# Performance work log

Measured on AMD Instinct MI355X. Metric: run time of the kernel, lower is better.

Reference implementation:

```python
import math
import jax, jax.numpy as jnp
from jax import lax


D_MODEL = 1024
BATCH = 4
SEQ = 8192
DEPTH = 4

N_MIXERS = 2
N_A = (DEPTH + 1) // 2
N_B = DEPTH // 2
A_HEADS = 16
A_QK_DIM = 64
A_V_DIM = 64
A_KV_RANK = 256
IDX_HEADS = 8
IDX_DIM = 64
TOPK_MAX = 256
A_SPLITS = [A_HEADS * A_QK_DIM,
            A_HEADS * A_QK_DIM + A_KV_RANK,
            A_HEADS * A_QK_DIM + A_KV_RANK + IDX_HEADS * IDX_DIM,
            A_HEADS * A_QK_DIM + A_KV_RANK + IDX_HEADS * IDX_DIM + IDX_DIM]
A_IN = A_SPLITS[-1] + IDX_HEADS
B_HEADS = 8
B_HEAD_DIM = 64
B_QK = 2 * B_HEADS * B_HEAD_DIM
B_IN = 3 * B_QK
REL_BUCKETS = 32
REL_MAX_DIST = 128
BIAS_HEADS = A_HEADS
D_FF = 4 * D_MODEL
Q_BLOCK = 128
LN_EPS = 1e-5
NEG = -1e30
DN_ALPHA = (2 * DEPTH) ** 0.25
DN_BETA = (8 * DEPTH) ** -0.25


def _layer_norm(x, g, b):
    xf = x.astype(jnp.float32)
    mu = jnp.mean(xf, -1, keepdims=True)
    var = jnp.mean(jnp.square(xf - mu), -1, keepdims=True)
    return ((xf - mu) * lax.rsqrt(var + LN_EPS)).astype(x.dtype) * g + b


def _rms_norm(x, g):
    xf = x.astype(jnp.float32)
    return (xf * lax.rsqrt(jnp.mean(xf * xf, -1, keepdims=True) + LN_EPS)).astype(x.dtype) * g


def _rel_bucket(dist):
    n = jnp.maximum(dist, 0)
    max_exact = REL_BUCKETS // 2
    nf = jnp.maximum(n, 1).astype(jnp.float32)
    large = max_exact + (jnp.log(nf / max_exact) / math.log(REL_MAX_DIST / max_exact)
                         * (REL_BUCKETS - max_exact)).astype(jnp.int32)
    large = jnp.minimum(large, REL_BUCKETS - 1)
    return jnp.where(n < max_exact, n, large)


def _to_blocks(a):
    B, S = a.shape[:2]
    return jnp.moveaxis(a.reshape(B, S // Q_BLOCK, Q_BLOCK, *a.shape[2:]), 1, 0)


def _from_blocks(a):
    nb, B, Q = a.shape[:3]
    return jnp.moveaxis(a, 0, 1).reshape(B, nb * Q, *a.shape[3:])


def _dsa_mixer(h, w_in, kv_norm, w_uk, w_uv, w_o, rel_bias):
    B, S, _ = h.shape
    topk = min(TOPK_MAX, S // 4)
    proj = h @ w_in
    q, ckv, iq, ik, iw = jnp.split(proj, A_SPLITS, axis=-1)
    q = q.reshape(B, S, A_HEADS, A_QK_DIM)
    ckv = _rms_norm(ckv, kv_norm)
    iq = iq.reshape(B, S, IDX_HEADS, IDX_DIM)
    iw = iw * (IDX_HEADS ** -0.5 * IDX_DIM ** -0.5)
    pos = jnp.arange(S, dtype=jnp.int32)

    def block(args):
        qb, iqb, iwb, tpos = args
        idx_logits = jnp.einsum('bqhd,bsd->bhqs', iqb, ik).astype(jnp.float32)
        score = jnp.einsum('bhqs,bqh->bqs', jax.nn.relu(idx_logits), iwb.astype(jnp.float32))
        causal = pos[None, :] <= tpos[:, None]
        score = jnp.where(causal[None], score, -jnp.inf)
        _, sel = lax.top_k(score, topk)
        valid = sel <= tpos[None, :, None]
        kv_sel = jax.vmap(lambda cb, ib: cb[ib])(ckv, sel)
        q_lat = jnp.einsum('bqhd,hdr->bqhr', qb, w_uk) * (A_QK_DIM ** -0.5)
        logits = jnp.einsum('bqhr,bqkr->bhqk', q_lat, kv_sel).astype(jnp.float32)
        bias = rel_bias[_rel_bucket(tpos[None, :, None] - sel)]
        logits = logits + jnp.transpose(bias, (0, 3, 1, 2))
        logits = jnp.where(valid[:, None], logits, NEG)
        p = jax.nn.softmax(logits, axis=-1).astype(h.dtype)
        o_lat = jnp.einsum('bhqk,bqkr->bqhr', p, kv_sel)
        return jnp.einsum('bqhr,hrd->bqhd', o_lat, w_uv)

    o = lax.map(block, (_to_blocks(q), _to_blocks(iq), _to_blocks(iw),
                        pos.reshape(S // Q_BLOCK, Q_BLOCK)))
    o = _from_blocks(o)
    return o.reshape(B, S, A_HEADS * A_V_DIM) @ w_o


def _diff_mixer(h, w_in, lam, subln_g, w_o, rel_bias, layer_idx):
    B, S, _ = h.shape
    lam_init = 0.8 - 0.6 * math.exp(-0.3 * layer_idx)
    proj = h @ w_in
    q, k, v = jnp.split(proj, 3, axis=-1)
    q = q.reshape(B, S, B_HEADS, 2, B_HEAD_DIM) * (B_HEAD_DIM ** -0.5)
    k = k.reshape(B, S, B_HEADS, 2, B_HEAD_DIM)
    v = v.reshape(B, S, B_HEADS, 2 * B_HEAD_DIM)
    lam_f = lam.astype(jnp.float32)
    lam_full = (jnp.exp(jnp.sum(lam_f[0] * lam_f[1])) - jnp.exp(jnp.sum(lam_f[2] * lam_f[3]))
                + lam_init)
    pos = jnp.arange(S, dtype=jnp.int32)

    def block(args):
        qb, tpos = args
        logits = jnp.einsum('bqhmd,bshmd->bhmqs', qb, k).astype(jnp.float32)
        bias = rel_bias[_rel_bucket(tpos[:, None] - pos[None, :])]
        bias = jnp.transpose(bias.reshape(Q_BLOCK, S, B_HEADS, 2), (2, 3, 0, 1))
        causal = pos[None, :] <= tpos[:, None]
        logits = jnp.where(causal, logits + bias, NEG)
        p = jax.nn.softmax(logits, axis=-1)
        a = p[:, :, 0] - lam_full * p[:, :, 1]
        return jnp.einsum('bhqs,bshe->bqhe', a.astype(h.dtype), v)

    o = _from_blocks(lax.map(block, (_to_blocks(q), pos.reshape(S // Q_BLOCK, Q_BLOCK))))
    o = _rms_norm(o, subln_g) * (1.0 - lam_init)
    return o.reshape(B, S, B_HEADS * 2 * B_HEAD_DIM) @ w_o


def _sqrelu_mlp(h, w1, w2):
    return jnp.square(jax.nn.relu(h @ w1)) @ w2


def setup_inputs(seed: int = 0) -> dict:
    key = jax.random.key(seed)
    ks = jax.random.split(key, 20)
    nrm = lambda k, shape, s: jax.random.normal(k, shape, jnp.float32) * s
    D = D_MODEL
    b_w_in = nrm(ks[10], (N_B, D, B_IN), D ** -0.5)
    b_w_in = b_w_in.at[..., 2 * B_QK:].multiply(DN_BETA)
    return {
        'x': nrm(ks[0], (BATCH, SEQ, D), 1.0),
        'c': nrm(ks[1], (BATCH, D), 1.0),
        'rel_bias': nrm(ks[2], (REL_BUCKETS, BIAS_HEADS), 0.5),
        'ada_w': nrm(ks[3], (DEPTH, D, 6 * D), 0.1 * D ** -0.5),
        'ada_b': nrm(ks[4], (DEPTH, 6 * D), 0.01),
        'ln_g': 1.0 + nrm(ks[5], (DEPTH, 2, D), 0.02),
        'ln_b': nrm(ks[6], (DEPTH, 2, D), 0.02),
        'a_w_in': nrm(ks[7], (N_A, D, A_IN), D ** -0.5),
        'a_kv_norm': 1.0 + nrm(ks[8], (N_A, A_KV_RANK), 0.02),
        'a_w_uk': nrm(ks[9], (N_A, A_HEADS, A_QK_DIM, A_KV_RANK), A_KV_RANK ** -0.5),
        'a_w_uv': nrm(ks[11], (N_A, A_HEADS, A_KV_RANK, A_V_DIM), DN_BETA * A_KV_RANK ** -0.5),
        'a_w_o': nrm(ks[12], (N_A, A_HEADS * A_V_DIM, D), DN_BETA * (A_HEADS * A_V_DIM) ** -0.5),
        'b_w_in': b_w_in,
        'b_lambda': nrm(ks[13], (N_B, 4, B_HEAD_DIM), 0.1),
        'b_subln': 1.0 + nrm(ks[14], (N_B, 2 * B_HEAD_DIM), 0.02),
        'b_w_o': nrm(ks[15], (N_B, B_QK, D), DN_BETA * B_QK ** -0.5),
        'mlp_w1': nrm(ks[16], (DEPTH, D, D_FF), D ** -0.5),
        'mlp_w2': nrm(ks[17], (DEPTH, D_FF, D), DN_BETA * D_FF ** -0.5),
    }


def reference(x, c, rel_bias, ada_w, ada_b, ln_g, ln_b,
              a_w_in, a_kv_norm, a_w_uk, a_w_uv, a_w_o,
              b_w_in, b_lambda, b_subln, b_w_o,
              mlp_w1, mlp_w2):
    mod = jnp.einsum('bd,lde->lbe', jax.nn.silu(c), ada_w) + ada_b[:, None]
    for i in range(DEPTH):
        sh_t, sc_t, g_t, sh_c, sc_c, g_c = [m[:, None] for m in jnp.split(mod[i], 6, axis=-1)]
        h = x * (1.0 + sc_t) + sh_t
        j = i // N_MIXERS
        if i % N_MIXERS == 0:
            y = _dsa_mixer(h, a_w_in[j], a_kv_norm[j], a_w_uk[j], a_w_uv[j], a_w_o[j], rel_bias)
        else:
            y = _diff_mixer(h, b_w_in[j], b_lambda[j], b_subln[j], b_w_o[j], rel_bias, i)
        x = _layer_norm(DN_ALPHA * x + (1.0 + g_t) * y, ln_g[i, 0], ln_b[i, 0])
        h = x * (1.0 + sc_c) + sh_c
        y = _sqrelu_mlp(h, mlp_w1[i], mlp_w2[i])
        x = _layer_norm(DN_ALPHA * x + (1.0 + g_c) * y, ln_g[i, 1], ln_b[i, 1])
    return x
```

## Files before the change

kernel.hip:

```cpp
#include <hip/hip_runtime.h>
#include <hip/hip_cooperative_groups.h>
#include <stdint.h>
#include <stdio.h>
namespace cg = cooperative_groups;

typedef unsigned short u16;
typedef short bf16x8 __attribute__((ext_vector_type(8)));
typedef short s16x4 __attribute__((ext_vector_type(4)));
typedef float f32x16 __attribute__((ext_vector_type(16)));
typedef float f32x4 __attribute__((ext_vector_type(4)));
typedef float f32x2 __attribute__((ext_vector_type(2)));
typedef __bf16 bf16x2_t __attribute__((ext_vector_type(2)));
typedef unsigned u32x4 __attribute__((ext_vector_type(4)));
typedef unsigned u32x2 __attribute__((ext_vector_type(2)));
typedef __attribute__((address_space(3))) s16x4* lds_s16x4_ptr;

#define DI __device__ __forceinline__
#ifndef PROBE_DUP
#define PROBE_DUP 0
#endif

constexpr int D = 1024, NBATCH = 4, S = 8192, T = NBATCH * S;
constexpr int A_INP = 1920;
constexpr float DN_ALPHA = 1.6817928305074292f;
constexpr float LOG2E = 1.4426950408889634f;
constexpr float LN_EPS = 1e-5f;
constexpr float NEGF = -1e30f;
constexpr int TOPK = 256;
constexpr int CAP = 704;
constexpr int LDS_BYTES = 72 * 1024;

constexpr size_t MB = 1024 * 1024;
constexpr size_t W_AIN = 0;
constexpr size_t W_UK = W_AIN + (size_t)2 * 1920 * 1024 * 2;
constexpr size_t W_UV = W_UK + (size_t)2 * 16 * 256 * 64 * 2;
constexpr size_t W_AO = W_UV + (size_t)2 * 16 * 256 * 64 * 2;
constexpr size_t W_BIN = W_AO + (size_t)2 * 1024 * 1024 * 2;
constexpr size_t W_BO = W_BIN + (size_t)2 * 3072 * 1024 * 2;
constexpr size_t W_W1 = W_BO + (size_t)2 * 1024 * 1024 * 2;
constexpr size_t W_W2 = W_W1 + (size_t)4 * 4096 * 1024 * 2;
constexpr size_t WS_MOD = W_W2 + (size_t)4 * 4096 * 1024 * 2;
constexpr size_t WS_H = WS_MOD + 1 * MB;
constexpr size_t WS_BIG = WS_H + 64 * MB;
constexpr size_t WS_BAR = WS_BIG + 256 * MB;
constexpr size_t B_Q = 0;
constexpr size_t B_IQ = 64 * MB;
constexpr size_t B_IK = 96 * MB;
constexpr size_t B_IW = 100 * MB;
constexpr size_t B_CKVRAW = 104 * MB;
constexpr size_t B_CKVN = 136 * MB;
constexpr size_t B_SEL = 152 * MB;
constexpr size_t B_K = 64 * MB;
constexpr size_t B_VT = 128 * MB;
constexpr size_t B_O = 192 * MB;

struct Params {
  const float *x, *c, *rel_bias, *ada_w, *ada_b, *ln_g, *ln_b, *a_w_in, *a_kv_norm, *a_w_uk, *a_w_uv, *a_w_o, *b_w_in,
      *b_lambda, *b_subln, *b_w_o, *mlp_w1, *mlp_w2;
  float* out;
  char* ws;
};

DI int opq_tid() {
  int t = threadIdx.x;
  asm volatile("" : "+v"(t));
  return t;
}
DI unsigned pk2(float lo, float hi) {
  f32x2 v = {lo, hi};
  bf16x2_t b = __builtin_convertvector(v, bf16x2_t);
  return __builtin_bit_cast(unsigned, b);
}
DI u16 f2bf(float x) { return (u16)(pk2(x, 0.f) & 0xffffu); }
DI float wave_sum(float v) {
#pragma unroll
  for (int o = 32; o >= 1; o >>= 1) v += __shfl_xor(v, o);
  return v;
}
DI f32x16 mfma32(bf16x8 a, bf16x8 b, f32x16 c) { return __builtin_amdgcn_mfma_f32_32x32x16_bf16(a, b, c, 0, 0, 0); }
DI f32x4 mfma16(bf16x8 a, bf16x8 b, f32x4 c) { return __builtin_amdgcn_mfma_f32_16x16x32_bf16(a, b, c, 0, 0, 0); }
DI int pi_row(int r) { return (r & ~12) | ((r & 4) << 1) | ((r & 8) >> 1); }

DI int rel_bucket(int n) {
  if (n < 16) return n;
  float nf = (float)n;
  int large = 16 + (int)(logf(nf / 16.f) / 2.0794415416798357f * 16.f);
  return large < 31 ? large : 31;
}

DI void tconv_phase(const float* __restrict__ src, u16* __restrict__ dst, int batch, int R, int C, int Cpad, char* smem,
                    int bid, int nb) {
  float* tile = (float*)smem;
  const int tid = opq_tid();
  const int tr = R / 64, tc = Cpad / 64;
  const int ntiles = batch * tr * tc;
  for (int it = bid; it < ntiles; it += nb) {
    const int bi = it / (tr * tc);
    const int rem = it - bi * (tr * tc);
    const int ri = rem / tc, ci = rem - ri * tc;
    const float* s = src + (size_t)bi * R * C;
    u16* d = dst + (size_t)bi * Cpad * R;
    __syncthreads();
#pragma unroll
    for (int k = 0; k < 4; k++) {
      const int r = (tid >> 4) + 16 * k;
      const int cl = (tid & 15) * 4;
      const int cc = ci * 64 + cl;
      f32x4 v = {0.f, 0.f, 0.f, 0.f};
      if (cc < C) v = *(const f32x4*)(s + (size_t)(ri * 64 + r) * C + cc);
      tile[r * 65 + cl + 0] = v[0];
      tile[r * 65 + cl + 1] = v[1];
      tile[r * 65 + cl + 2] = v[2];
      tile[r * 65 + cl + 3] = v[3];
    }
    __syncthreads();
#pragma unroll
    for (int k = 0; k < 2; k++) {
      const int cl = (tid >> 3) + 32 * k;
      const int r8 = (tid & 7) * 8;
      u32x4 o;
      o[0] = pk2(tile[(r8 + 0) * 65 + cl], tile[(r8 + 1) * 65 + cl]);
      o[1] = pk2(tile[(r8 + 2) * 65 + cl], tile[(r8 + 3) * 65 + cl]);
      o[2] = pk2(tile[(r8 + 4) * 65 + cl], tile[(r8 + 5) * 65 + cl]);
      o[3] = pk2(tile[(r8 + 6) * 65 + cl], tile[(r8 + 7) * 65 + cl]);
      *(u32x4*)(d + (size_t)(ci * 64 + cl) * R + ri * 64 + r8) = o;
    }
  }
}

DI void mod_phase(const Params& p, float* mod, char* smem, int bid, int nb) {
  float* sc = (float*)smem;
  float* red = sc + 4096;
  const int tid = opq_tid(), lane = tid & 63, w = __builtin_amdgcn_readfirstlane(tid >> 6);
  __syncthreads();
  for (int i = tid; i < 4096; i += 256) {
    float v = p.c[i];
    sc[i] = v / (1.f + expf(-v));
  }
  __syncthreads();
  for (int it = bid; it < 4 * 384; it += nb) {
    const int l = it / 384, e0 = (it - l * 384) * 16;
    const int ds = lane >> 4, ec = lane & 15;
    const float* wp = p.ada_w + ((size_t)l * 1024 + w * 256 + ds) * 6144 + e0 + ec;
    float a0 = 0, a1 = 0, a2 = 0, a3 = 0;
#pragma unroll 16
    for (int d = 0; d < 64; d++) {
      float wv = wp[(size_t)(4 * d) * 6144];
      int dd = w * 256 + 4 * d + ds;
      a0 += sc[dd] * wv;
// ... 40 lines not shown
    o[3] = pk2(v1[2], v1[3]);
    *(u32x4*)(h + e) = o;
  }
}

DI void ln_phase(float* z, const float* __restrict__ g, const float* __restrict__ bt, const float* modn, int sh_off,
                 u16* __restrict__ h, int bid, int nb) {
  const int tid = opq_tid(), lane = tid & 63, w = __builtin_amdgcn_readfirstlane(tid >> 6);
  for (int row = bid * 4 + w; row < T; row += nb * 4) {
    f32x4* zp = (f32x4*)(z + (size_t)row * 1024);
    f32x4 v[4];
#pragma unroll
    for (int c = 0; c < 4; c++) v[c] = zp[c * 64 + lane];
    float s = 0;
#pragma unroll
    for (int c = 0; c < 4; c++) s += v[c][0] + v[c][1] + v[c][2] + v[c][3];
    const float mu = wave_sum(s) * (1.f / 1024.f);
    float q = 0;
#pragma unroll
    for (int c = 0; c < 4; c++) {
      v[c] = v[c] - mu;
      q += v[c][0] * v[c][0] + v[c][1] * v[c][1] + v[c][2] * v[c][2] + v[c][3] * v[c][3];
    }
    const float rstd = rsqrtf(wave_sum(q) * (1.f / 1024.f) + LN_EPS);
    const int b = row >> 13;
#pragma unroll
    for (int c = 0; c < 4; c++) {
      const int d = c * 256 + lane * 4;
      f32x4 y = v[c] * rstd * *(const f32x4*)(g + d) + *(const f32x4*)(bt + d);
      zp[c * 64 + lane] = y;
      if (modn) {
        const float* m = modn + (size_t)b * 6144 + sh_off;
        f32x4 hv = y * (1.f + *(const f32x4*)(m + 1024 + d)) + *(const f32x4*)(m + d);
        u32x2 o;
        o[0] = pk2(hv[0], hv[1]);
        o[1] = pk2(hv[2], hv[3]);
        *(u32x2*)(h + (size_t)row * 1024 + d) = o;
      }
    }
  }
}

enum { EPI_AIN = 0, EPI_BIN = 1, EPI_RES = 2, EPI_SQRELU = 3 };
struct EpiArgs {
  u16 *o0, *o1, *o2;
  float *f0, *f1;
  const float* xin;
  const float* g;
};

template <int EPI>
DI void gemm_phase(const u16* __restrict__ A, const u16* __restrict__ Bt, int M, int N, int K, const EpiArgs& ea,
                   char* smem, int bid, int nb) {
  constexpr int MI = 4, BM = 64 * MI;
  u16* As = (u16*)smem;
  u16* Bs = As + BM * 72;
  const int tid = opq_tid(), lane = tid & 63, w = __builtin_amdgcn_readfirstlane(tid >> 6), wm = w >> 1, wn = w & 1, l31 = lane & 31, lh = lane >> 5;
  const int ntn = N / 128, ntm = M / BM, nt = ntn * ntm, nk = K / 64;
  const int lr = tid >> 3, lc = (tid & 7) * 8;
  const int xcd = bid & 7, nbx = nb >> 3, cntx = (ntm >> 3) * ntn;
  (void)nt;
  for (int sq = bid >> 3; sq < cntx; sq += nbx) {
    const int tmx = sq / ntn, tn = sq - tmx * ntn;
    const int tm = tmx * 8 + xcd;
    const int m0 = tm * BM, n0 = tn * 128;
    f32x16 acc[MI][2];
#pragma unroll
    for (int i = 0; i < MI; i++)
#pragma unroll
      for (int j = 0; j < 2; j++)
#pragma unroll
        for (int r = 0; r < 16; r++) acc[i][j][r] = 0.f;
    u32x4 ra[2 * MI], rb[4];
    const u16* ap = A + (size_t)(m0 + lr) * K + lc;
    const u16* bp = Bt + (size_t)(n0 + lr) * K + lc;
#pragma unroll
    for (int i = 0; i < 2 * MI; i++) ra[i] = *(const u32x4*)(ap + (size_t)i * 32 * K);
#pragma unroll
    for (int i = 0; i < 4; i++) rb[i] = *(const u32x4*)(bp + (size_t)i * 32 * K);
    __syncthreads();
#pragma unroll
    for (int i = 0; i < 2 * MI; i++) *(u32x4*)&As[(lr + 32 * i) * 72 + lc] = ra[i];
#pragma unroll
    for (int i = 0; i < 4; i++) *(u32x4*)&Bs[(lr + 32 * i) * 72 + lc] = rb[i];
    __syncthreads();
    for (int kt = 0; kt < nk; kt++) {
      if (kt + 1 < nk) {
#pragma unroll
        for (int i = 0; i < 2 * MI; i++) ra[i] = *(const u32x4*)(ap + (size_t)i * 32 * K + (kt + 1) * 64);
#pragma unroll
        for (int i = 0; i < 4; i++) rb[i] = *(const u32x4*)(bp + (size_t)i * 32 * K + (kt + 1) * 64);
      }
#pragma unroll
      for (int ks = 0; ks < 4; ks++) {
        bf16x8 af[MI], b0, b1;
#pragma unroll
        for (int i = 0; i < MI; i++) af[i] = *(const bf16x8*)&As[(wm * 32 * MI + 32 * i + l31) * 72 + ks * 16 + lh * 8];
        b0 = *(const bf16x8*)&Bs[(wn * 64 + l31) * 72 + ks * 16 + lh * 8];
        b1 = *(const bf16x8*)&Bs[(wn * 64 + 32 + l31) * 72 + ks * 16 + lh * 8];
#pragma unroll
        for (int i = 0; i < MI; i++) {
          acc[i][0] = mfma32(b0, af[i], acc[i][0]);
          acc[i][1] = mfma32(b1, af[i], acc[i][1]);
        }
      }
      __syncthreads();
      if (kt + 1 < nk) {
#pragma unroll
        for (int i = 0; i < 2 * MI; i++) *(u32x4*)&As[(lr + 32 * i) * 72 + lc] = ra[i];
#pragma unroll
        for (int i = 0; i < 4; i++) *(u32x4*)&Bs[(lr + 32 * i) * 72 + lc] = rb[i];
        __syncthreads();
      }
    }
    const int bidx = m0 >> 13;
#pragma unroll
    for (int i = 0; i < MI; i++) {
      const int row = m0 + wm * 32 * MI + 32 * i + l31;
#pragma unroll
      for (int j = 0; j < 2; j++) {
#pragma unroll
        for (int r4 = 0; r4 < 4; r4++) {
          const int col = n0 + wn * 64 + 32 * j + 8 * r4 + 4 * lh;
          float v[4];
#pragma unroll
          for (int q = 0; q < 4; q++) v[q] = acc[i][j][4 * r4 + q];
          if (EPI == EPI_AIN) {
            if (col < 1024) {
              u32x2 o;
              o[0] = pk2(v[0], v[1]);
              o[1] = pk2(v[2], v[3]);
              *(u32x2*)(ea.o0 + (size_t)row * 1024 + col) = o;
            } else if (col < 1280) {
              *(f32x4*)(ea.f0 + (size_t)row * 256 + (col - 1024)) = (f32x4){v[0], v[1], v[2], v[3]};
            } else if (col < 1792) {
              u32x2 o;
              o[0] = pk2(v[0], v[1]);
              o[1] = pk2(v[2], v[3]);
              *(u32x2*)(ea.o1 + (size_t)row * 512 + (col - 1280)) = o;
            } else if (col < 1856) {
              const int d = col - 1792;
              const int sidx = row & 8191;
              const size_t off = (size_t)(row >> 13) * S * 64 +
                                 ((size_t)((sidx >> 5) * 4 + (d >> 4)) * 64 + 32 * ((d >> 3) & 1) + (sidx & 31)) * 8 + (d & 7);
              u32x2 o;
              o[0] = pk2(v[0], v[1]);
              o[1] = pk2(v[2], v[3]);
              *(u32x2*)(ea.o2 + off) = o;
            } else if (col < 1864) {
              const float sc = 0.044194173824159216f;
              *(f32x4*)(ea.f1 + (size_t)row * 8 + (col - 1856)) = (f32x4){v[0] * sc, v[1] * sc, v[2] * sc, v[3] * sc};
            }
          } else if (EPI == EPI_BIN) {
            if (col < 1024) {
              const float sc = 0.125f * LOG2E;
              u32x2 o;
              o[0] = pk2(v[0] * sc, v[1] * sc);
              o[1] = pk2(v[2] * sc, v[3] * sc);
              *(u32x2*)(ea.o0 + (size_t)row * 1024 + col) = o;
            } else if (col < 2048) {
              u32x2 o;
              o[0] = pk2(v[0], v[1]);
              o[1] = pk2(v[2], v[3]);
              *(u32x2*)(ea.o1 + (size_t)row * 1024 + (col - 1024)) = o;
// ... 403 lines not shown
          const bf16x8 a = (bf16x8){lo[0], lo[1], lo[2], lo[3], hi[0], hi[1], hi[2], hi[3]};
          O[rt] = mfma16(a, pB, O[rt]);
          if ((rt & 3) == 3) asm volatile("" ::: "memory");
        }
        __builtin_amdgcn_wave_barrier();
        if (ch == 7) {
          float lt = l_run;
          lt += __shfl_xor(lt, 16);
          lt += __shfl_xor(lt, 32);
          const float inv = 1.f / lt;
#pragma unroll
          for (int rt = 0; rt < 16; rt++) {
            u32x2 ov;
            ov[0] = pk2(O[rt][0] * inv, O[rt][1] * inv);
            ov[1] = pk2(O[rt][2] * inv, O[rt][3] * inv);
            *(u32x2*)(ql + ((size_t)qloc * 16 + l15) * 256 + rt * 16 + 4 * g) = ov;
          }
        }
        idx_c = idx_n;
        idx_n = idx_nn;
      }
    }
    __syncthreads();
    for (int hh = 0; hh < 4; hh++) {
      const int h = 4 * w + hh;
      bf16x8 bo[8];
#pragma unroll
      for (int ks = 0; ks < 8; ks++) bo[ks] = *(const bf16x8*)(ql + ((size_t)l15 * 16 + h) * 256 + ks * 32 + g * 8);
#pragma unroll
      for (int et = 0; et < 4; et++) {
        f32x4 acc = {0.f, 0.f, 0.f, 0.f};
#pragma unroll
        for (int ks = 0; ks < 8; ks++) {
          bf16x8 a = *(const bf16x8*)(wuv + ((size_t)h * 64 + et * 16 + l15) * 256 + ks * 32 + g * 8);
          acc = mfma16(a, bo[ks], acc);
        }
        u32x2 ov;
        ov[0] = pk2(acc[0], acc[1]);
        ov[1] = pk2(acc[2], acc[3]);
        *(u32x2*)(o + (tb + t0 + l15) * 1024 + h * 64 + et * 16 + 4 * g) = ov;
      }
    }
    __syncthreads();
  }
}

DI void diffattn_phase(const u16* __restrict__ q, const u16* __restrict__ k, const u16* __restrict__ vT,
                       u16* __restrict__ o, const float* __restrict__ rel_bias, const float* __restrict__ lam,
                       const float* __restrict__ subln, int layer_idx, char* smem, int bid, int nb) {
  constexpr int KS = 136, VS = 72;
  u16* Ks = (u16*)smem;
  u16* Vs = Ks + 64 * KS;
  float* exch = (float*)smem;
  float* btab = (float*)(smem + 36 * 1024);
  int* lut = (int*)(smem + 36 * 1024 + 1040);
  float* misc = (float*)(smem + 36 * 1024 + 1040 + 512);
  const int tid = opq_tid(), lane = tid & 63, w = __builtin_amdgcn_readfirstlane(tid >> 6), l31 = lane & 31, lh = lane >> 5;
  const int qsub = w >> 1, m = w & 1;
  const float lam_init = 0.8f - 0.6f * expf(-0.3f * (float)layer_idx);
  __syncthreads();
  if (tid < 128) lut[tid] = rel_bucket(tid);
  if (w == 0) {
    float p1 = lam[lane] * lam[64 + lane], p2 = lam[128 + lane] * lam[192 + lane];
    p1 = wave_sum(p1);
    p2 = wave_sum(p2);
    if (lane == 0) misc[0] = expf(p1) - expf(p2) + lam_init;
  }
  __syncthreads();
  const float lam_full = misc[0];
  const int xcd = bid & 7, loc = bid >> 3, nbx = nb >> 3;
  const int rph = (S / 64) / nbx;
  const int prow = pi_row(l31);
  for (int rd = 0; rd < 4 * rph; rd++) {
    const int hh = rd / rph, r = rd - hh * rph;
    const int bh = xcd + 8 * hh;
    const int kk = r >> 1;
    const int qb = (r & 1) ? (kk * nbx + loc) : ((S / 64 - 1) - kk * nbx - loc);
    const int b = bh >> 3, h = bh & 7;
    const int q0 = qb * 64, tq0 = q0 + 32 * qsub, t = tq0 + l31;
    const size_t tb = (size_t)b * S;
    __syncthreads();
    for (int i = tid; i < 258; i += 256) {
      const int n = i >> 1, mm = i & 1;
      const int bk = n < 128 ? lut[n] : 31;
      btab[i] = rel_bias[bk * 16 + 2 * h + mm] * LOG2E;
    }
    bf16x8 qf[4];
#pragma unroll
    for (int ks = 0; ks < 4; ks++) qf[ks] = *(const bf16x8*)(q + (tb + t) * 1024 + h * 128 + m * 64 + ks * 16 + lh * 8);
    f32x16 O[4];
#pragma unroll
    for (int et = 0; et < 4; et++)
#pragma unroll
      for (int r = 0; r < 16; r++) O[et][r] = 0.f;
    float m_run = NEGF, l_run = 0.f;
    const int nkt = qb + 1;
    u32x4 rk[4], rv[4];
    const u16* kp = k + tb * 1024 + h * 128;
    const u16* vp = vT + ((size_t)(b * 8 + h) * 128) * 8192;
#pragma unroll
    for (int i = 0; i < 4; i++) {
      const int id = tid + 256 * i;
      rk[i] = *(const u32x4*)(kp + (size_t)(id >> 4) * 1024 + (id & 15) * 8);
      rv[i] = *(const u32x4*)(vp + (size_t)(id >> 3) * 8192 + (id & 7) * 8);
    }
#pragma unroll
    for (int i = 0; i < 4; i++) {
      const int id = tid + 256 * i;
      *(u32x4*)&Ks[(id >> 4) * KS + (id & 15) * 8] = rk[i];
      *(u32x4*)&Vs[(id >> 3) * VS + (id & 7) * 8] = rv[i];
    }
    __syncthreads();
    const float cfar = btab[256 + m];
    for (int kt = 0; kt < nkt; kt++) {
      if (kt + 1 < nkt) {
#pragma unroll
        for (int i = 0; i < 4; i++) {
          const int id = tid + 256 * i;
          rk[i] = *(const u32x4*)(kp + (size_t)((kt + 1) * 64 + (id >> 4)) * 1024 + (id & 15) * 8);
          rv[i] = *(const u32x4*)(vp + (size_t)(id >> 3) * 8192 + (kt + 1) * 64 + (id & 7) * 8);
        }
      }
      const int s_tile = kt * 64;
      const int nblk = (s_tile + 32 <= tq0 + 31) ? 2 : 1;
#pragma unroll 1
      for (int kb = 0; kb < nblk; kb++) {
        const int s0 = s_tile + 32 * kb;
        const bool nearb = (tq0 - (s0 + 31)) < 128;
        const bool first = (kt == 0) && (kb == 0);
        const float mref = first ? 0.f : m_run;
        const float cinit = nearb ? -mref : (cfar - mref);
        f32x16 acc;
#pragma unroll
        for (int r = 0; r < 16; r++) acc[r] = cinit;
#pragma unroll
        for (int ks = 0; ks < 4; ks++) {
          bf16x8 a = *(const bf16x8*)&Ks[(32 * kb + prow) * KS + m * 64 + ks * 16 + lh * 8];
          acc = mfma32(a, qf[ks], acc);
        }
        if (nearb) {
#pragma unroll
          for (int r = 0; r < 16; r++) {
            const int key = s0 + 16 * (r >> 3) + 8 * lh + (r & 7);
            const int n = t - key;
            const int nc = n < 0 ? 0 : (n > 128 ? 128 : n);
            const float bv = btab[nc * 2 + m];
            acc[r] = (n < 0) ? NEGF : acc[r] + bv;
          }
        }
        float mx = acc[0];
#pragma unroll
        for (int r = 1; r < 16; r++) mx = fmaxf(mx, acc[r]);
        mx = fmaxf(mx, __shfl_xor(mx, 32));
        if (first || __ballot(mx > 8.f)) {
          const float dlt = first ? mx : fmaxf(mx, 0.f);
          const float scl = __builtin_amdgcn_exp2f(-dlt);
#pragma unroll
          for (int r = 0; r < 16; r++) acc[r] -= dlt;
#pragma unroll
          for (int et = 0; et < 4; et++)
#pragma unroll
            for (int r = 0; r < 16; r++) O[et][r] *= scl;
          l_run *= scl;
          m_run = mref + dlt;
        }
        float ps = 0.f;
#pragma unroll
        for (int r = 0; r < 16; r++) {
          const float pv = __builtin_amdgcn_exp2f(acc[r]);
          acc[r] = pv;
          ps += pv;
        }
        l_run += ps;
#pragma unroll
        for (int s2 = 0; s2 < 2; s2++) {
          u32x4 pw;
          pw[0] = pk2(acc[8 * s2 + 0], acc[8 * s2 + 1]);
          pw[1] = pk2(acc[8 * s2 + 2], acc[8 * s2 + 3]);
          pw[2] = pk2(acc[8 * s2 + 4], acc[8 * s2 + 5]);
          pw[3] = pk2(acc[8 * s2 + 6], acc[8 * s2 + 7]);
          const bf16x8 pB = __builtin_bit_cast(bf16x8, pw);
#pragma unroll
          for (int et = 0; et < 4; et++) {
            bf16x8 a = *(const bf16x8*)&Vs[(32 * et + l31) * VS + 32 * kb + 16 * s2 + 8 * lh];
            O[et] = mfma32(a, pB, O[et]);
          }
        }
      }
      __syncthreads();
      if (kt + 1 < nkt) {
#pragma unroll
        for (int i = 0; i < 4; i++) {
          const int id = tid + 256 * i;
          *(u32x4*)&Ks[(id >> 4) * KS + (id & 15) * 8] = rk[i];
          *(u32x4*)&Vs[(id >> 3) * VS + (id & 7) * 8] = rv[i];
        }
        __syncthreads();
      }
    }
    float lt = l_run + __shfl_xor(l_run, 32);
    const float inv = 1.f / lt;
    if (m == 1) {
#pragma unroll
      for (int et = 0; et < 4; et++)
#pragma unroll
        for (int r = 0; r < 16; r++) {
          const int e = 32 * et + (r & 3) + 8 * (r >> 2) + 4 * lh;
          exch[(qsub * 128 + e) * 32 + l31] = O[et][r] * inv;
        }
    }
    __syncthreads();
    if (m == 0) {
      float ss = 0.f;
#pragma unroll
      for (int et = 0; et < 4; et++)
#pragma unroll
        for (int r = 0; r < 16; r++) {
          const int e = 32 * et + (r & 3) + 8 * (r >> 2) + 4 * lh;
          const float v = O[et][r] * inv - lam_full * exch[(qsub * 128 + e) * 32 + l31];
          O[et][r] = v;
          ss += v * v;
        }
      ss += __shfl_xor(ss, 32);
      const float rs = rsqrtf(ss * (1.f / 128.f) + LN_EPS);
      const float osc = 1.f - lam_init;
#pragma unroll
      for (int et = 0; et < 4; et++)
#pragma unroll
        for (int r4 = 0; r4 < 4; r4++) {
          const int e = 32 * et + 8 * r4 + 4 * lh;
          const f32x4 gv = *(const f32x4*)(subln + e);
          u32x2 ov;
          ov[0] = pk2(O[et][4 * r4 + 0] * rs * gv[0] * osc, O[et][4 * r4 + 1] * rs * gv[1] * osc);
          ov[1] = pk2(O[et][4 * r4 + 2] * rs * gv[2] * osc, O[et][4 * r4 + 3] * rs * gv[3] * osc);
          *(u32x2*)(o + (tb + t) * 1024 + h * 128 + e) = ov;
        }
    }
  }
}

#define XB_TMO      128
#define XB_XCNT(j)  (256  + 64 * (j))
#define XB_XSUB(j)  (1280 + 64 * (j))
#define XB_XGEN(j)  (2304 + 64 * (j))
#define XB_TOP      3328
#define XB_TOPGEN   3392
// ... 43 lines not shown
  if (threadIdx.x == 0) {
    XcdBarrier b = b0;
    b.x = __builtin_amdgcn_readfirstlane(xb_xcc_id());
    unsigned* bar = b.bar;
    asm volatile("" : "+s"(bar));
    __builtin_amdgcn_s_waitcnt(0);
    unsigned nloc = b.st[0], nx = b.st[1];
    if (nloc == 0u) { xcd_barrier_complete(bar, b.x, nloc, nx); b.st[0] = nloc; b.st[1] = nx; }
    const unsigned old = xb_add(&bar[XB_XSUB(b.x)], 1u);
    const unsigned gen = old / nloc;
    if (old + 1u == (gen + 1u) * nloc) {
      __builtin_amdgcn_fence(__ATOMIC_RELEASE, "agent");
      asm volatile("s_waitcnt vmcnt(0)" ::: "memory");
      const unsigned og = xb_add(&bar[XB_TOP], 1u);
      const unsigned tg = og / nx;
      if (og + 1u == (tg + 1u) * nx) xb_add(&bar[XB_TOPGEN], 1u);
      else XB_SPIN(xb_ld(&bar[XB_TOPGEN]) == tg, bar);
      __builtin_amdgcn_fence(__ATOMIC_ACQUIRE, "agent");
      xb_add(&bar[XB_XGEN(b.x)], 1u);
      asm volatile("s_waitcnt vmcnt(0)" ::: "memory");
    } else {
      XB_SPIN(xb_ld(&bar[XB_XGEN(b.x)]) == gen, bar);
      __builtin_amdgcn_fence(__ATOMIC_ACQUIRE, "agent");
      asm volatile("s_waitcnt vmcnt(0)" ::: "memory");
    }
  }
  __syncthreads();
}

#define DECL_WS_PTRS(ws) \
  u16* w_ain = (u16*)(ws + W_AIN); \
  u16* w_uk = (u16*)(ws + W_UK); \
  u16* w_uv = (u16*)(ws + W_UV); \
  u16* w_ao = (u16*)(ws + W_AO); \
  u16* w_bin = (u16*)(ws + W_BIN); \
  u16* w_bo = (u16*)(ws + W_BO); \
  u16* w_w1 = (u16*)(ws + W_W1); \
  u16* w_w2 = (u16*)(ws + W_W2); \
  float* mod = (float*)(ws + WS_MOD); \
  u16* hbuf = (u16*)(ws + WS_H); \
  char* big = ws + WS_BIG; \
  u16* qbuf = (u16*)(big + B_Q); \
  u16* iqbuf = (u16*)(big + B_IQ); \
  u16* ikbuf = (u16*)(big + B_IK); \
  float* iwbuf = (float*)(big + B_IW); \
  float* ckvraw = (float*)(big + B_CKVRAW); \
  u16* ckvn = (u16*)(big + B_CKVN); \
  u16* selbuf = (u16*)(big + B_SEL); \
  u16* kbuf = (u16*)(big + B_K); \
  u16* vtbuf = (u16*)(big + B_VT); \
  u16* obuf = (u16*)(big + B_O); \
  u16* hid = (u16*)big;

__global__ void __launch_bounds__(256, 2) hybrid_fwd(Params p) {
  __shared__ __attribute__((aligned(16))) char smem[LDS_BYTES];
  cg::grid_group grid = cg::this_grid();
  const int bid = blockIdx.x, nb = gridDim.x;
  char* ws = p.ws;
  unsigned* bar = (unsigned*)(ws + WS_BAR);
  volatile LAS unsigned* xst = (volatile LAS unsigned*)(smem + LDS_BYTES - 16);
  if (threadIdx.x < 2) xst[threadIdx.x] = 0u;
  __syncthreads();
  const XcdBarrier xb = xcd_barrier_post(bar, xst);

  {
  DECL_WS_PTRS(ws)
  (void)qbuf; (void)iqbuf; (void)ikbuf; (void)iwbuf; (void)ckvraw; (void)ckvn; (void)selbuf; (void)kbuf; (void)vtbuf; (void)obuf; (void)hid;
  tconv_phase(p.a_w_in, w_ain, 2, 1024, 1864, A_INP, smem, bid, nb);
  tconv_phase(p.a_w_uk, w_uk, 32, 64, 256, 256, smem, bid, nb);
  tconv_phase(p.a_w_uv, w_uv, 32, 256, 64, 64, smem, bid, nb);
  tconv_phase(p.a_w_o, w_ao, 2, 1024, 1024, 1024, smem, bid, nb);
  tconv_phase(p.b_w_in, w_bin, 2, 1024, 3072, 3072, smem, bid, nb);
  tconv_phase(p.b_w_o, w_bo, 2, 1024, 1024, 1024, smem, bid, nb);
  tconv_phase(p.mlp_w1, w_w1, 4, 1024, 4096, 4096, smem, bid, nb);
  tconv_phase(p.mlp_w2, w_w2, 4, 4096, 1024, 1024, smem, bid, nb);
  mod_phase(p, mod, smem, bid, nb);
  grid.sync();
  h0_phase(p.x, mod, hbuf, bid, nb);
  xcd_barrier(xb);
  }

#pragma unroll 1
  for (int sl = 0; sl < 8; sl++) {
    char* wsl = p.ws;
    asm volatile("" : "+s"(wsl));
    DECL_WS_PTRS(wsl)
    const int i = sl >> 1, j = i >> 1;
    const float* modi = mod + (size_t)i * 4 * 6144;
    const u16* Ares;
    const u16* Wres;
    int Kres, goff;
    if ((sl & 1) == 0) {
      if ((i & 1) == 0) {
        EpiArgs ea{};
        ea.o0 = qbuf; ea.f0 = ckvraw; ea.o1 = iqbuf; ea.o2 = ikbuf; ea.f1 = iwbuf;
        for (int rep = 0; rep < (PROBE_DUP == 4 ? 2 : 1); rep++) gemm_phase<EPI_AIN>(hbuf, w_ain + (size_t)j * A_INP * 1024, T, A_INP, 1024, ea, smem, bid, nb);
        xcd_barrier(xb);
        ckvnorm_phase(ckvraw, p.a_kv_norm + j * 256, ckvn, bid, nb);
        for (int rep = 0; rep < (PROBE_DUP == 2 ? 2 : 1); rep++) indexer_phase(iqbuf, ikbuf, iwbuf, selbuf, smem, bid, nb);
        xcd_barrier(xb);
        for (int rep = 0; rep < (PROBE_DUP == 3 ? 2 : 1); rep++) sparse_phase(qbuf, ckvn, selbuf, w_uk + (size_t)j * 16 * 256 * 64, w_uv + (size_t)j * 16 * 256 * 64, p.rel_bias,
                     hbuf, obuf, smem, bid, nb);
        xcd_barrier(xb);
        Wres = w_ao + (size_t)j * 1024 * 1024;
      } else {
        EpiArgs ea{};
        ea.o0 = qbuf; ea.o1 = kbuf; ea.o2 = vtbuf;
        for (int rep = 0; rep < (PROBE_DUP == 4 ? 2 : 1); rep++) gemm_phase<EPI_BIN>(hbuf, w_bin + (size_t)j * 3072 * 1024, T, 3072, 1024, ea, smem, bid, nb);
        xcd_barrier(xb);
        for (int rep = 0; rep < (PROBE_DUP == 1 ? 2 : 1); rep++) diffattn_phase(qbuf, kbuf, vtbuf, obuf, p.rel_bias, p.b_lambda + j * 256, p.b_subln + j * 128, i, smem, bid, nb);
        xcd_barrier(xb);
        Wres = w_bo + (size_t)j * 1024 * 1024;
      }
      Ares = obuf; Kres = 1024; goff = 2 * 1024;
    } else {
      EpiArgs ea{};
      ea.o0 = hid;
      for (int rep = 0; rep < (PROBE_DUP == 4 ? 2 : 1); rep++) gemm_phase<EPI_SQRELU>(hbuf, w_w1 + (size_t)i * 4096 * 1024, T, 4096, 1024, ea, smem, bid, nb);
      xcd_barrier(xb);
      Ares = hid; Wres = w_w2 + (size_t)i * 4096 * 1024; Kres = 4096; goff = 5 * 1024;
    }
    {
      EpiArgs ea{};
      ea.f0 = p.out;
      ea.xin = (sl == 0) ? p.x : (const float*)p.out;
      ea.g = modi + goff;
      gemm_phase<EPI_RES>(Ares, Wres, T, 1024, Kres, ea, smem, bid, nb);
    }
    xcd_barrier(xb);
    {
      const float* modn = ((sl & 1) == 0) ? modi : (i < 3 ? modi + 4 * 6144 : (const float*)nullptr);
      const int sh_off = ((sl & 1) == 0) ? 3 * 1024 : 0;
      ln_phase(p.out, p.ln_g + (size_t)(i * 2 + (sl & 1)) * 1024, p.ln_b + (size_t)(i * 2 + (sl & 1)) * 1024, modn, sh_off,
               hbuf, bid, nb);
    }
    xcd_barrier(xb);
  }
}

extern "C" void kernel_launch(void* const* d_in, const int* in_sizes, int n_in, void* d_out, int out_size, void* d_ws,
                              size_t ws_size, hipStream_t stream) {
  static int grid_blocks = 0;
  if (!grid_blocks) {
    int dev = 0, cus = 0, per_cu = 0;
    hipGetDevice(&dev);
    hipDeviceGetAttribute(&cus, hipDeviceAttributeMultiprocessorCount, dev);
    hipOccupancyMaxActiveBlocksPerMultiprocessor(&per_cu, hybrid_fwd, 256, 0);
    if (per_cu < 1) per_cu = 1;
    if (per_cu > 2) per_cu = 2;
    grid_blocks = cus * per_cu;
    if (grid_blocks > 512) grid_blocks = 512;
  }
  Params p{};
  p.x = (const float*)d_in[0];
  p.c = (const float*)d_in[1];
  p.rel_bias = (const float*)d_in[2];
  p.ada_w = (const float*)d_in[3];
  p.ada_b = (const float*)d_in[4];
  p.ln_g = (const float*)d_in[5];
  p.ln_b = (const float*)d_in[6];
  p.a_w_in = (const float*)d_in[7];
  p.a_kv_norm = (const float*)d_in[8];
  p.a_w_uk = (const float*)d_in[9];
  p.a_w_uv = (const float*)d_in[10];
  p.a_w_o = (const float*)d_in[11];
  p.b_w_in = (const float*)d_in[12];
  p.b_lambda = (const float*)d_in[13];
  p.b_subln = (const float*)d_in[14];
  p.b_w_o = (const float*)d_in[15];
  p.mlp_w1 = (const float*)d_in[16];
  p.mlp_w2 = (const float*)d_in[17];
  p.out = (float*)d_out;
  p.ws = (char*)d_ws;
  hipMemsetAsync((char*)d_ws + WS_BAR, 0, XCD_BAR_WORDS * 4, stream);
  void* args[] = {&p};
  hipError_t e = hipLaunchCooperativeKernel((void*)hybrid_fwd, dim3(grid_blocks), dim3(256), args, 0, stream);
  if (e != hipSuccess) fprintf(stderr, "cooperative launch failed: %s (grid %d)\n", hipGetErrorString(e), grid_blocks);
}
```

Baseline: 11.23 ms.

## Use 512-thread blocks with 256x256 GEMM tiles and 128-row attention blocks

```diff
diff --git a/kernel.hip b/kernel.hip
--- a/kernel.hip
+++ b/kernel.hip
@@ -21,7 +21,7 @@
 #endif
 
 constexpr int D = 1024, NBATCH = 4, S = 8192, T = NBATCH * S;
-constexpr int A_INP = 1920;
+constexpr int A_INP = 2048;
 constexpr float DN_ALPHA = 1.6817928305074292f;
 constexpr float LOG2E = 1.4426950408889634f;
 constexpr float LN_EPS = 1e-5f;
@@ -32,7 +32,7 @@
 
 constexpr size_t MB = 1024 * 1024;
 constexpr size_t W_AIN = 0;
-constexpr size_t W_UK = W_AIN + (size_t)2 * 1920 * 1024 * 2;
+constexpr size_t W_UK = W_AIN + (size_t)2 * 2048 * 1024 * 2;
 constexpr size_t W_UV = W_UK + (size_t)2 * 16 * 256 * 64 * 2;
 constexpr size_t W_AO = W_UV + (size_t)2 * 16 * 256 * 64 * 2;
 constexpr size_t W_BIN = W_AO + (size_t)2 * 1024 * 1024 * 2;
@@ -62,6 +62,11 @@
 };
 
 DI int opq_tid() {
+  int t = threadIdx.x & 255;
+  asm volatile("" : "+v"(t));
+  return t;
+}
+DI int opq_tid8() {
   int t = threadIdx.x;
   asm volatile("" : "+v"(t));
   return t;
@@ -94,7 +99,8 @@
   const int tid = opq_tid();
   const int tr = R / 64, tc = Cpad / 64;
   const int ntiles = batch * tr * tc;
-  for (int it = bid; it < ntiles; it += nb) {
+  for (int it0 = 0; it0 < ntiles; it0 += nb) {
+    const int it = (it0 + bid < ntiles) ? it0 + bid : ntiles - 1;
     const int bi = it / (tr * tc);
     const int rem = it - bi * (tr * tc);
     const int ri = rem / tc, ci = rem - ri * tc;
@@ -241,18 +247,18 @@
 template <int EPI>
 DI void gemm_phase(const u16* __restrict__ A, const u16* __restrict__ Bt, int M, int N, int K, const EpiArgs& ea,
                    char* smem, int bid, int nb) {
-  constexpr int MI = 4, BM = 64 * MI;
+  constexpr int MI = 4, BM = 64 * MI, BN = 256;
   u16* As = (u16*)smem;
   u16* Bs = As + BM * 72;
-  const int tid = opq_tid(), lane = tid & 63, w = __builtin_amdgcn_readfirstlane(tid >> 6), wm = w >> 1, wn = w & 1, l31 = lane & 31, lh = lane >> 5;
-  const int ntn = N / 128, ntm = M / BM, nt = ntn * ntm, nk = K / 64;
+  const int tid = opq_tid8(), lane = tid & 63, w = __builtin_amdgcn_readfirstlane(tid >> 6), wm = w >> 2, wn = w & 3, l31 = lane & 31, lh = lane >> 5;
+  const int ntn = N / BN, ntm = M / BM, nt = ntn * ntm, nk = K / 64;
   const int lr = tid >> 3, lc = (tid & 7) * 8;
   const int xcd = bid & 7, nbx = nb >> 3, cntx = (ntm >> 3) * ntn;
   (void)nt;
   for (int sq = bid >> 3; sq < cntx; sq += nbx) {
     const int tmx = sq / ntn, tn = sq - tmx * ntn;
     const int tm = tmx * 8 + xcd;
-    const int m0 = tm * BM, n0 = tn * 128;
+    const int m0 = tm * BM, n0 = tn * BN;
     f32x16 acc[MI][2];
 #pragma unroll
     for (int i = 0; i < MI; i++)
@@ -260,25 +266,25 @@
       for (int j = 0; j < 2; j++)
 #pragma unroll
         for (int r = 0; r < 16; r++) acc[i][j][r] = 0.f;
-    u32x4 ra[2 * MI], rb[4];
+    u32x4 ra[4], rb[4];
     const u16* ap = A + (size_t)(m0 + lr) * K + lc;
     const u16* bp = Bt + (size_t)(n0 + lr) * K + lc;
 #pragma unroll
-    for (int i = 0; i < 2 * MI; i++) ra[i] = *(const u32x4*)(ap + (size_t)i * 32 * K);
-#pragma unroll
-    for (int i = 0; i < 4; i++) rb[i] = *(const u32x4*)(bp + (size_t)i * 32 * K);
+    for (int i = 0; i < 4; i++) ra[i] = *(const u32x4*)(ap + (size_t)i * 64 * K);
+#pragma unroll
+    for (int i = 0; i < 4; i++) rb[i] = *(const u32x4*)(bp + (size_t)i * 64 * K);
     __syncthreads();
 #pragma unroll
-    for (int i = 0; i < 2 * MI; i++) *(u32x4*)&As[(lr + 32 * i) * 72 + lc] = ra[i];
-#pragma unroll
-    for (int i = 0; i < 4; i++) *(u32x4*)&Bs[(lr + 32 * i) * 72 + lc] = rb[i];
+    for (int i = 0; i < 4; i++) *(u32x4*)&As[(lr + 64 * i) * 72 + lc] = ra[i];
+#pragma unroll
+    for (int i = 0; i < 4; i++) *(u32x4*)&Bs[(lr + 64 * i) * 72 + lc] = rb[i];
     __syncthreads();
     for (int kt = 0; kt < nk; kt++) {
       if (kt + 1 < nk) {
 #pragma unroll
-        for (int i = 0; i < 2 * MI; i++) ra[i] = *(const u32x4*)(ap + (size_t)i * 32 * K + (kt + 1) * 64);
-#pragma unroll
-        for (int i = 0; i < 4; i++) rb[i] = *(const u32x4*)(bp + (size_t)i * 32 * K + (kt + 1) * 64);
+        for (int i = 0; i < 4; i++) ra[i] = *(const u32x4*)(ap + (size_t)i * 64 * K + (kt + 1) * 64);
+#pragma unroll
+        for (int i = 0; i < 4; i++) rb[i] = *(const u32x4*)(bp + (size_t)i * 64 * K + (kt + 1) * 64);
       }
 #pragma unroll
       for (int ks = 0; ks < 4; ks++) {
@@ -296,9 +302,9 @@
       __syncthreads();
       if (kt + 1 < nk) {
 #pragma unroll
-        for (int i = 0; i < 2 * MI; i++) *(u32x4*)&As[(lr + 32 * i) * 72 + lc] = ra[i];
-#pragma unroll
-        for (int i = 0; i < 4; i++) *(u32x4*)&Bs[(lr + 32 * i) * 72 + lc] = rb[i];
+        for (int i = 0; i < 4; i++) *(u32x4*)&As[(lr + 64 * i) * 72 + lc] = ra[i];
+#pragma unroll
+        for (int i = 0; i < 4; i++) *(u32x4*)&Bs[(lr + 64 * i) * 72 + lc] = rb[i];
         __syncthreads();
       }
     }
@@ -808,10 +814,10 @@
   u16* Ks = (u16*)smem;
   u16* Vs = Ks + 64 * KS;
   float* exch = (float*)smem;
-  float* btab = (float*)(smem + 36 * 1024);
-  int* lut = (int*)(smem + 36 * 1024 + 1040);
-  float* misc = (float*)(smem + 36 * 1024 + 1040 + 512);
-  const int tid = opq_tid(), lane = tid & 63, w = __builtin_amdgcn_readfirstlane(tid >> 6), l31 = lane & 31, lh = lane >> 5;
+  float* btab = (float*)(smem + 66 * 1024);
+  int* lut = (int*)(smem + 66 * 1024 + 1040);
+  float* misc = (float*)(smem + 66 * 1024 + 1040 + 512);
+  const int tid = opq_tid8(), lane = tid & 63, w = __builtin_amdgcn_readfirstlane(tid >> 6), l31 = lane & 31, lh = lane >> 5;
   const int qsub = w >> 1, m = w & 1;
   const float lam_init = 0.8f - 0.6f * expf(-0.3f * (float)layer_idx);
   __syncthreads();
@@ -825,18 +831,18 @@
   __syncthreads();
   const float lam_full = misc[0];
   const int xcd = bid & 7, loc = bid >> 3, nbx = nb >> 3;
-  const int rph = (S / 64) / nbx;
+  const int rph = (S / 128) / nbx;
   const int prow = pi_row(l31);
   for (int rd = 0; rd < 4 * rph; rd++) {
     const int hh = rd / rph, r = rd - hh * rph;
     const int bh = xcd + 8 * hh;
     const int kk = r >> 1;
-    const int qb = (r & 1) ? (kk * nbx + loc) : ((S / 64 - 1) - kk * nbx - loc);
+    const int qb = (r & 1) ? (kk * nbx + loc) : ((S / 128 - 1) - kk * nbx - loc);
     const int b = bh >> 3, h = bh & 7;
-    const int q0 = qb * 64, tq0 = q0 + 32 * qsub, t = tq0 + l31;
+    const int q0 = qb * 128, tq0 = q0 + 32 * qsub, t = tq0 + l31;
     const size_t tb = (size_t)b * S;
     __syncthreads();
-    for (int i = tid; i < 258; i += 256) {
+    for (int i = tid; i < 258; i += 512) {
       const int n = i >> 1, mm = i & 1;
       const int bk = n < 128 ? lut[n] : 31;
       btab[i] = rel_bias[bk * 16 + 2 * h + mm] * LOG2E;
@@ -850,19 +856,19 @@
 #pragma unroll
       for (int r = 0; r < 16; r++) O[et][r] = 0.f;
     float m_run = NEGF, l_run = 0.f;
-    const int nkt = qb + 1;
-    u32x4 rk[4], rv[4];
+    const int nkt = 2 * qb + 2;
+    u32x4 rk[2], rv[2];
     const u16* kp = k + tb * 1024 + h * 128;
     const u16* vp = vT + ((size_t)(b * 8 + h) * 128) * 8192;
 #pragma unroll
-    for (int i = 0; i < 4; i++) {
-      const int id = tid + 256 * i;
+    for (int i = 0; i < 2; i++) {
+      const int id = tid + 512 * i;
       rk[i] = *(const u32x4*)(kp + (size_t)(id >> 4) * 1024 + (id & 15) * 8);
       rv[i] = *(const u32x4*)(vp + (size_t)(id >> 3) * 8192 + (id & 7) * 8);
     }
 #pragma unroll
-    for (int i = 0; i < 4; i++) {
-      const int id = tid + 256 * i;
+    for (int i = 0; i < 2; i++) {
+      const int id = tid + 512 * i;
       *(u32x4*)&Ks[(id >> 4) * KS + (id & 15) * 8] = rk[i];
       *(u32x4*)&Vs[(id >> 3) * VS + (id & 7) * 8] = rv[i];
     }
@@ -871,14 +877,15 @@
     for (int kt = 0; kt < nkt; kt++) {
       if (kt + 1 < nkt) {
 #pragma unroll
-        for (int i = 0; i < 4; i++) {
-          const int id = tid + 256 * i;
+        for (int i = 0; i < 2; i++) {
+          const int id = tid + 512 * i;
           rk[i] = *(const u32x4*)(kp + (size_t)((kt + 1) * 64 + (id >> 4)) * 1024 + (id & 15) * 8);
           rv[i] = *(const u32x4*)(vp + (size_t)(id >> 3) * 8192 + (kt + 1) * 64 + (id & 7) * 8);
         }
       }
       const int s_tile = kt * 64;
-      const int nblk = (s_tile + 32 <= tq0 + 31) ? 2 : 1;
+      const int remk = tq0 + 31 - s_tile;
+      const int nblk = remk < 0 ? 0 : (remk >= 32 ? 2 : 1);
 #pragma unroll 1
       for (int kb = 0; kb < nblk; kb++) {
         const int s0 = s_tile + 32 * kb;
@@ -946,8 +953,8 @@
       __syncthreads();
       if (kt + 1 < nkt) {
 #pragma unroll
-        for (int i = 0; i < 4; i++) {
-          const int id = tid + 256 * i;
+        for (int i = 0; i < 2; i++) {
+          const int id = tid + 512 * i;
           *(u32x4*)&Ks[(id >> 4) * KS + (id & 15) * 8] = rk[i];
           *(u32x4*)&Vs[(id >> 3) * VS + (id & 7) * 8] = rv[i];
         }
@@ -1097,13 +1104,16 @@
   u16* obuf = (u16*)(big + B_O); \
   u16* hid = (u16*)big;
 
-__global__ void __launch_bounds__(256, 2) hybrid_fwd(Params p) {
-  __shared__ __attribute__((aligned(16))) char smem[LDS_BYTES];
+__global__ void __launch_bounds__(512, 2) hybrid_fwd(Params p) {
+  __shared__ __attribute__((aligned(16))) char smem[2 * LDS_BYTES];
   cg::grid_group grid = cg::this_grid();
   const int bid = blockIdx.x, nb = gridDim.x;
+  const int half = __builtin_amdgcn_readfirstlane((int)(threadIdx.x >> 8));
+  const int vb = half * nb + bid, nvb = 2 * nb;
+  char* smh = smem + half * LDS_BYTES;
   char* ws = p.ws;
   unsigned* bar = (unsigned*)(ws + WS_BAR);
-  volatile LAS unsigned* xst = (volatile LAS unsigned*)(smem + LDS_BYTES - 16);
+  volatile LAS unsigned* xst = (volatile LAS unsigned*)(smem + 2 * LDS_BYTES - 16);
   if (threadIdx.x < 2) xst[threadIdx.x] = 0u;
   __syncthreads();
   const XcdBarrier xb = xcd_barrier_post(bar, xst);
@@ -1111,17 +1121,17 @@
   {
   DECL_WS_PTRS(ws)
   (void)qbuf; (void)iqbuf; (void)ikbuf; (void)iwbuf; (void)ckvraw; (void)ckvn; (void)selbuf; (void)kbuf; (void)vtbuf; (void)obuf; (void)hid;
-  tconv_phase(p.a_w_in, w_ain, 2, 1024, 1864, A_INP, smem, bid, nb);
-  tconv_phase(p.a_w_uk, w_uk, 32, 64, 256, 256, smem, bid, nb);
-  tconv_phase(p.a_w_uv, w_uv, 32, 256, 64, 64, smem, bid, nb);
-  tconv_phase(p.a_w_o, w_ao, 2, 1024, 1024, 1024, smem, bid, nb);
-  tconv_phase(p.b_w_in, w_bin, 2, 1024, 3072, 3072, smem, bid, nb);
-  tconv_phase(p.b_w_o, w_bo, 2, 1024, 1024, 1024, smem, bid, nb);
-  tconv_phase(p.mlp_w1, w_w1, 4, 1024, 4096, 4096, smem, bid, nb);
-  tconv_phase(p.mlp_w2, w_w2, 4, 4096, 1024, 1024, smem, bid, nb);
-  mod_phase(p, mod, smem, bid, nb);
+  tconv_phase(p.a_w_in, w_ain, 2, 1024, 1864, A_INP, smh, vb, nvb);
+  tconv_phase(p.a_w_uk, w_uk, 32, 64, 256, 256, smh, vb, nvb);
+  tconv_phase(p.a_w_uv, w_uv, 32, 256, 64, 64, smh, vb, nvb);
+  tconv_phase(p.a_w_o, w_ao, 2, 1024, 1024, 1024, smh, vb, nvb);
+  tconv_phase(p.b_w_in, w_bin, 2, 1024, 3072, 3072, smh, vb, nvb);
+  tconv_phase(p.b_w_o, w_bo, 2, 1024, 1024, 1024, smh, vb, nvb);
+  tconv_phase(p.mlp_w1, w_w1, 4, 1024, 4096, 4096, smh, vb, nvb);
+  tconv_phase(p.mlp_w2, w_w2, 4, 4096, 1024, 1024, smh, vb, nvb);
+  mod_phase(p, mod, smh, vb, nvb);
   grid.sync();
-  h0_phase(p.x, mod, hbuf, bid, nb);
+  h0_phase(p.x, mod, hbuf, vb, nvb);
   xcd_barrier(xb);
   }
 
@@ -1141,11 +1151,11 @@
         ea.o0 = qbuf; ea.f0 = ckvraw; ea.o1 = iqbuf; ea.o2 = ikbuf; ea.f1 = iwbuf;
         for (int rep = 0; rep < (PROBE_DUP == 4 ? 2 : 1); rep++) gemm_phase<EPI_AIN>(hbuf, w_ain + (size_t)j * A_INP * 1024, T, A_INP, 1024, ea, smem, bid, nb);
         xcd_barrier(xb);
-        ckvnorm_phase(ckvraw, p.a_kv_norm + j * 256, ckvn, bid, nb);
-        for (int rep = 0; rep < (PROBE_DUP == 2 ? 2 : 1); rep++) indexer_phase(iqbuf, ikbuf, iwbuf, selbuf, smem, bid, nb);
+        ckvnorm_phase(ckvraw, p.a_kv_norm + j * 256, ckvn, vb, nvb);
+        for (int rep = 0; rep < (PROBE_DUP == 2 ? 2 : 1); rep++) indexer_phase(iqbuf, ikbuf, iwbuf, selbuf, smh, vb, nvb);
         xcd_barrier(xb);
         for (int rep = 0; rep < (PROBE_DUP == 3 ? 2 : 1); rep++) sparse_phase(qbuf, ckvn, selbuf, w_uk + (size_t)j * 16 * 256 * 64, w_uv + (size_t)j * 16 * 256 * 64, p.rel_bias,
-                     hbuf, obuf, smem, bid, nb);
+                     hbuf, obuf, smh, vb, nvb);
         xcd_barrier(xb);
         Wres = w_ao + (size_t)j * 1024 * 1024;
       } else {
@@ -1177,7 +1187,7 @@
       const float* modn = ((sl & 1) == 0) ? modi : (i < 3 ? modi + 4 * 6144 : (const float*)nullptr);
       const int sh_off = ((sl & 1) == 0) ? 3 * 1024 : 0;
       ln_phase(p.out, p.ln_g + (size_t)(i * 2 + (sl & 1)) * 1024, p.ln_b + (size_t)(i * 2 + (sl & 1)) * 1024, modn, sh_off,
-               hbuf, bid, nb);
+               hbuf, vb, nvb);
     }
     xcd_barrier(xb);
   }
@@ -1190,11 +1200,10 @@
     int dev = 0, cus = 0, per_cu = 0;
     hipGetDevice(&dev);
     hipDeviceGetAttribute(&cus, hipDeviceAttributeMultiprocessorCount, dev);
-    hipOccupancyMaxActiveBlocksPerMultiprocessor(&per_cu, hybrid_fwd, 256, 0);
-    if (per_cu < 1) per_cu = 1;
-    if (per_cu > 2) per_cu = 2;
-    grid_blocks = cus * per_cu;
-    if (grid_blocks > 512) grid_blocks = 512;
+    hipOccupancyMaxActiveBlocksPerMultiprocessor(&per_cu, hybrid_fwd, 512, 0);
+    (void)per_cu;
+    grid_blocks = cus;
+    if (grid_blocks > 256) grid_blocks = 256;
   }
   Params p{};
   p.x = (const float*)d_in[0];
@@ -1219,6 +1228,6 @@
   p.ws = (char*)d_ws;
   hipMemsetAsync((char*)d_ws + WS_BAR, 0, XCD_BAR_WORDS * 4, stream);
   void* args[] = {&p};
-  hipError_t e = hipLaunchCooperativeKernel((void*)hybrid_fwd, dim3(grid_blocks), dim3(256), args, 0, stream);
+  hipError_t e = hipLaunchCooperativeKernel((void*)hybrid_fwd, dim3(grid_blocks), dim3(512), args, 0, stream);
   if (e != hipSuccess) fprintf(stderr, "cooperative launch failed: %s (grid %d)\n", hipGetErrorString(e), grid_blocks);
 }
```

After: 10.84 ms. -3.4%, faster.
